# Kernel tuning notes

Measured on AMD Instinct MI355X. Metric: run time of the kernel, lower is better.

## Reference

```python
import jax, jax.numpy as jnp
from jax import lax
import numpy as np

D_MODEL = 1024
BATCH = 4
SEQ = 4096
DEPTH = 2

GRID_W = 64
CTX_LEN = 256
N_MIXERS = 2
D_FF = 2816
NORM_EPS = 1e-6
CONV_W = 4
CONV_LEFT = CONV_W // 2
D_RNN = 1024
LRU_HEADS = 4
LRU_BW = D_RNN // LRU_HEADS
LRU_C = 8.0
DN_HEADS = 8
DN_DK = 128
DN_DV = 128
DN_CHUNK = 64
DN_QK = DN_HEADS * DN_DK
DN_VW = DN_HEADS * DN_DV
DN_QKV = 2 * DN_QK + DN_VW
DN_PROJ = DN_QKV + DN_VW + 4 * DN_HEADS


F32 = jnp.float32


def rms_norm(x, g):
    xf = x.astype(F32)
    y = xf * lax.rsqrt(jnp.mean(xf * xf, axis=-1, keepdims=True) + NORM_EPS)
    return (y * g.astype(F32)).astype(x.dtype)


def l2norm(x):
    xf = x.astype(F32)
    return xf * lax.rsqrt(jnp.sum(xf * xf, axis=-1, keepdims=True) + NORM_EPS)


def adaln(x, g, m):
    return rms_norm(x, g) * (1.0 + m[:, 1]) + m[:, 0]


def swiglu(h, w_in, w_out):
    gu = h @ w_in
    return (jax.nn.silu(gu[..., :D_FF]) * gu[..., D_FF:]) @ w_out


def centred_conv(u, w, b=None):
    t = u.shape[1]
    up = jnp.pad(u, ((0, 0), (CONV_LEFT, CONV_W - 1 - CONV_LEFT), (0, 0)))
    out = up[:, 0:t] * w[0]
    for j in range(1, CONV_W):
        out = out + up[:, j:j + t] * w[j]
    if b is not None:
        out = out + b
    return out


def to_col_major(h, rows):
    b, s, d = h.shape
    return h.reshape(b, rows, GRID_W, d).transpose(0, 2, 1, 3).reshape(b, s, d)


def from_col_major(h, rows):
    b, s, d = h.shape
    return h.reshape(b, GRID_W, rows, d).transpose(0, 2, 1, 3).reshape(b, s, d)


def linear_scan(a, b, h0):
    b = b.at[:, 0].add(a[:, 0] * h0)

    def combine(l, r):
        return (l[0] * r[0], r[0] * l[1] + r[1])

    _, h = lax.associative_scan(combine, (a, b), axis=1)
    return h


def lru_dir_gates(u, w_gate, b_gate, lam):
    bsz, t, _ = u.shape
    gates = jnp.einsum('bthi,ghij->gbthj', u.reshape(bsz, t, LRU_HEADS, LRU_BW), w_gate)
    gates = jax.nn.sigmoid((gates.reshape(2, bsz, t, D_RNN) + b_gate[:, None, None, :]).astype(F32))
    log_a = -LRU_C * gates[0] * jax.nn.softplus(-lam.astype(F32))
    a = jnp.exp(log_a)
    bterm = jnp.sqrt(-jnp.expm1(2.0 * log_a)) * gates[1] * u.astype(F32)
    return a, bterm


def lru_bidir(u, w_gate, b_gate, lam, h0_f, h0_b):
    a_f, b_f = lru_dir_gates(u, w_gate[0], b_gate[0], lam[0])
    h_f = linear_scan(a_f, b_f, h0_f)
    a_b, b_b = lru_dir_gates(jnp.flip(u, 1), w_gate[1], b_gate[1], lam[1])
    h_b_rev = linear_scan(a_b, b_b, h0_b)
    return h_f + jnp.flip(h_b_rev, 1), h_f[:, -1], h_b_rev[:, -1]


def rglru_mixer(h_lat, h_ctx, w_in, conv_w, conv_b, w_gate, b_gate, lam, w_out, ctx_out):
    def branch_in(h):
        p = h @ w_in
        return p[..., :D_RNN], centred_conv(p[..., D_RNN:], conv_w, conv_b)

    def readout(y, r):
        return (jax.nn.gelu(y.astype(F32)) * r) @ w_out

    y_c, u_c = branch_in(h_ctx)
    h0 = jnp.zeros((h_ctx.shape[0], D_RNN), F32)
    r_c, s_f, s_b = lru_bidir(u_c, w_gate, b_gate, lam, h0, h0)
    y_l, u_l = branch_in(h_lat)
    r_l, _, _ = lru_bidir(u_l, w_gate, b_gate, lam, s_f, s_b)
    out = readout(y_l, r_l).astype(h_lat.dtype)
    out_c = readout(y_c, r_c).astype(h_ctx.dtype) if ctx_out else None
    return out, out_c


def chunk_gated_delta(q, k, v, g, beta, s0):
    bsz, t, h, _ = q.shape
    dv = v.shape[-1]
    c = DN_CHUNK
    n = t // c

    def chunks(a):
        a = a.reshape((bsz, n, c, h) + a.shape[3:])
        return jnp.moveaxis(jnp.moveaxis(a, 1, 0), 3, 2)

    q, k, v = (chunks(a.astype(F32)) for a in (q, k, v))
    g = chunks(g.astype(F32))
    beta = chunks(beta.astype(F32))
    g_cum = jnp.cumsum(g, axis=-1)
    idx = jnp.arange(c)
    incl = idx[:, None] >= idx[None, :]
    strict = idx[:, None] > idx[None, :]
    decay = jnp.exp(jnp.where(incl, g_cum[..., :, None] - g_cum[..., None, :], -jnp.inf))
    kb = k * beta[..., None]
    a_mat = jnp.where(strict, jnp.einsum('nbhcd,nbhed->nbhce', kb, k) * decay, 0.0) + jnp.eye(c, dtype=F32)
    rhs = jnp.concatenate([v * beta[..., None], kb * jnp.exp(g_cum)[..., None]], axis=-1)
    sol = lax.linalg.triangular_solve(a_mat, rhs, left_side=True, lower=True, unit_diagonal=True)
    u, w = sol[..., :dv], sol[..., dv:]
    qk = jnp.einsum('nbhcd,nbhed->nbhce', q, k) * decay
    q_dec = q * jnp.exp(g_cum)[..., None]
    k_dec = k * jnp.exp(g_cum[..., -1:] - g_cum)[..., None]
    g_tot = jnp.exp(g_cum[..., -1])

    def step(s, inp):
        qk_c, qd_c, kd_c, u_c, w_c, gt_c = inp
        v_new = u_c - jnp.einsum('bhcd,bhde->bhce', w_c, s)
        o = jnp.einsum('bhcd,bhde->bhce', qd_c, s) + jnp.einsum('bhce,bhef->bhcf', qk_c, v_new)
        s = s * gt_c[..., None, None] + jnp.einsum('bhcd,bhce->bhde', kd_c, v_new)
        return s, o

    s_fin, o = lax.scan(step, s0, (qk, q_dec, k_dec, u, w, g_tot))
    o = o.transpose(1, 0, 3, 2, 4).reshape(bsz, t, h, dv)
    return o, s_fin


def dn_inputs(h, w_in, conv_w, a_log, dt_bias):
    bsz, t, _ = h.shape
    proj = h @ w_in
    qkv = jax.nn.silu(centred_conv(proj[..., :DN_QKV], conv_w))
    q = l2norm(qkv[..., :DN_QK].reshape(bsz, t, DN_HEADS, DN_DK)) * (DN_DK ** -0.5)
    k = l2norm(qkv[..., DN_QK:2 * DN_QK].reshape(bsz, t, DN_HEADS, DN_DK))
    v = qkv[..., 2 * DN_QK:].reshape(bsz, t, DN_HEADS, DN_DV).astype(F32)
    z = proj[..., DN_QKV:DN_QKV + DN_VW].reshape(bsz, t, DN_HEADS, DN_DV)
    ab = proj[..., DN_QKV + DN_VW:].astype(F32).reshape(bsz, t, 2, 2, DN_HEADS)
    g = -jnp.exp(a_log.astype(F32)) * jax.nn.softplus(ab[:, :, 0] + dt_bias.astype(F32))
    beta = jax.nn.sigmoid(ab[:, :, 1])
    return q, k, v, z, g, beta


def dn_bidir(q, k, v, g, beta, s0_f, s0_b):
    o_f, s_f = chunk_gated_delta(q, k, v, g[:, :, 0], beta[:, :, 0], s0_f)
    fl = lambda a: jnp.flip(a, 1)
    o_b, s_b = chunk_gated_delta(fl(q), fl(k), fl(v), fl(g[:, :, 1]), fl(beta[:, :, 1]), s0_b)
    return o_f + fl(o_b), s_f, s_b


def deltanet_mixer(h_lat, h_ctx, w_in, conv_w, a_log, dt_bias, g_norm, w_out, ctx_out):
    def readout(o, z):
        y = rms_norm(o, g_norm) * jax.nn.silu(z.astype(F32))
        return y.reshape(o.shape[0], o.shape[1], DN_VW) @ w_out

    qc, kc, vc, zc, gc, bc = dn_inputs(h_ctx, w_in, conv_w, a_log, dt_bias)
    s0 = jnp.zeros((h_ctx.shape[0], DN_HEADS, DN_DK, DN_DV), F32)
    oc, s_f, s_b = dn_bidir(qc, kc, vc, gc, bc, s0, s0)
    q, k, v, z, g, beta = dn_inputs(h_lat, w_in, conv_w, a_log, dt_bias)
    o, _, _ = dn_bidir(q, k, v, g, beta, s_f, s_b)
    out = readout(o, z).astype(h_lat.dtype)
    out_c = readout(oc, zc).astype(h_ctx.dtype) if ctx_out else None
    return out, out_c


def setup_inputs(seed: int = 0) -> dict:
    key = jax.random.key(seed)
    ks = jax.random.split(key, 24)
    n_a = (DEPTH + 1) // 2
    n_b = DEPTH // 2
    nrm = lambda k, shape, fan_in, gain=1.0: gain * jax.random.normal(k, shape, F32) * (fan_in ** -0.5)
    a_base = jax.random.uniform(ks[13], (n_a, 2, D_RNN), F32, 0.9, 0.999) ** (1.0 / LRU_C)
    dt = jnp.exp(jax.random.uniform(ks[17], (n_b, 2, DN_HEADS), F32, np.log(1e-3), np.log(1e-1)))
    return {
        "x": jax.random.normal(ks[0], (BATCH, SEQ, D_MODEL), F32),
        "c": jax.random.normal(ks[1], (BATCH, D_MODEL), F32),
        "ctx": jax.random.normal(ks[2], (BATCH, CTX_LEN, D_MODEL), F32),
        "c_ctx": jax.random.normal(ks[3], (D_MODEL,), F32),
        "w_ada": nrm(ks[4], (DEPTH, D_MODEL, 9 * D_MODEL), D_MODEL, 0.5),
        "b_ada": 0.02 * jax.random.normal(ks[5], (DEPTH, 9 * D_MODEL), F32),
        "g_sub": 1.0 + 0.05 * jax.random.normal(ks[6], (DEPTH, 3, D_MODEL), F32),
        "ffn_w_in": nrm(ks[7], (DEPTH, 2, D_MODEL, 2 * D_FF), D_MODEL),
        "ffn_w_out": nrm(ks[8], (DEPTH, 2, D_FF, D_MODEL), D_FF),
        "lru_w_in": nrm(ks[9], (n_a, D_MODEL, 2 * D_RNN), D_MODEL),
        "lru_conv_w": nrm(ks[10], (n_a, CONV_W, D_RNN), CONV_W),
        "lru_conv_b": 0.02 * jax.random.normal(ks[11], (n_a, D_RNN), F32),
        "lru_w_gate": nrm(ks[12], (n_a, 2, 2, LRU_HEADS, LRU_BW, LRU_BW), LRU_BW),
        "lru_b_gate": 0.02 * jax.random.normal(ks[14], (n_a, 2, 2, D_RNN), F32),
        "lru_lambda": jnp.log(a_base) - jnp.log1p(-a_base),
        "lru_w_out": nrm(ks[15], (n_a, D_RNN, D_MODEL), D_RNN),
        "dn_w_in": nrm(ks[16], (n_b, D_MODEL, DN_PROJ), D_MODEL),
        "dn_conv_w": nrm(ks[18], (n_b, CONV_W, DN_QKV), CONV_W),
        "dn_a_log": jnp.log(jax.random.uniform(ks[19], (n_b, 2, DN_HEADS), F32, 1.0, 16.0)),
        "dn_dt_bias": dt + jnp.log(-jnp.expm1(-dt)),
        "dn_g_norm": 1.0 + 0.05 * jax.random.normal(ks[20], (n_b, DN_DV), F32),
        "dn_w_out": nrm(ks[21], (n_b, DN_VW, D_MODEL), DN_VW),
        "g_final": 1.0 + 0.05 * jax.random.normal(ks[22], (D_MODEL,), F32),
    }


def reference(x, c, ctx, c_ctx, w_ada, b_ada, g_sub, ffn_w_in, ffn_w_out,
              lru_w_in, lru_conv_w, lru_conv_b, lru_w_gate, lru_b_gate, lru_lambda, lru_w_out,
              dn_w_in, dn_conv_w, dn_a_log, dn_dt_bias, dn_g_norm, dn_w_out, g_final):
    bsz, seq, d = x.shape
    rows = seq // GRID_W
    c_silu = jax.nn.silu(c)
    cc_silu = jax.nn.silu(c_ctx)[None]
    xc = ctx
    for i in range(DEPTH):
        last = i == DEPTH - 1
        j = i // N_MIXERS
        m = (c_silu @ w_ada[i] + b_ada[i]).reshape(bsz, 3, 3, 1, d)
        mc = (cc_silu @ w_ada[i] + b_ada[i]).reshape(1, 3, 3, 1, d)
        x = x + 0.5 * m[:, 0, 2] * swiglu(adaln(x, g_sub[i, 0], m[:, 0]), ffn_w_in[i, 0], ffn_w_out[i, 0])
        xc = xc + 0.5 * mc[:, 0, 2] * swiglu(adaln(xc, g_sub[i, 0], mc[:, 0]), ffn_w_in[i, 0], ffn_w_out[i, 0])
        h = adaln(x, g_sub[i, 1], m[:, 1])
        hc = adaln(xc, g_sub[i, 1], mc[:, 1])
        if i % N_MIXERS == 0:
            o, oc = rglru_mixer(h, hc, lru_w_in[j], lru_conv_w[j], lru_conv_b[j], lru_w_gate[j],
                                lru_b_gate[j], lru_lambda[j], lru_w_out[j], not last)
        else:
            o, oc = deltanet_mixer(to_col_major(h, rows), hc, dn_w_in[j], dn_conv_w[j], dn_a_log[j],
                                   dn_dt_bias[j], dn_g_norm[j], dn_w_out[j], not last)
            o = from_col_major(o, rows)
        x = x + m[:, 1, 2] * o
        x = x + 0.5 * m[:, 2, 2] * swiglu(adaln(x, g_sub[i, 2], m[:, 2]), ffn_w_in[i, 1], ffn_w_out[i, 1])
        if not last:
            xc = xc + mc[:, 1, 2] * oc
            xc = xc + 0.5 * mc[:, 2, 2] * swiglu(adaln(xc, g_sub[i, 2], mc[:, 2]), ffn_w_in[i, 1], ffn_w_out[i, 1])
    return rms_norm(x, g_final)
```

## Files before the change

### kernel.hip

```cpp
#include <hip/hip_runtime.h>
#include <cstdio>
#include <cstdint>

#ifndef MK_PER_PHASE
#define MK_PER_PHASE 0
#endif

#define LAS __attribute__((address_space(3)))
typedef unsigned short bf16_t;
typedef short bf16x8 __attribute__((ext_vector_type(8)));
typedef float f32x4 __attribute__((ext_vector_type(4)));
typedef float f32x2 __attribute__((ext_vector_type(2)));
typedef unsigned u32x4 __attribute__((ext_vector_type(4)));
typedef unsigned u32x2 __attribute__((ext_vector_type(2)));

constexpr int D = 1024, NB = 4, SEQ = 4096, CTXL = 256, DFF = 2816;
constexpr int ML = NB * SEQ, MC = NB * CTXL, MT = ML + MC;
constexpr int NQ = MT / 64;
constexpr int MODL = 5 * 9 * D;
constexpr int DNP = 4128, DNPP = 4352;
constexpr float EPS = 1e-6f;

constexpr size_t MiB = 1u << 20;
constexpr size_t WS_CTL = 0, CTL_ZERO_BYTES = 2 * MiB;
// ... 530 lines not shown
        carry[o] = st; st = agga[o] * st + aggb[o];
    }
}
typedef float f32x16 __attribute__((ext_vector_type(16)));
__device__ __forceinline__ int kperm(int s, int hh, int j) { return 16 * s + 8 * (j >> 2) + 4 * hh + (j & 3); }
__device__ __forceinline__ int crow(int reg, int hh) { return (reg & 3) + 8 * (reg >> 2) + 4 * hh; }
__device__ __forceinline__ size_t dn_frag_off(int q, int h, int seg, int f, int l) {
    return ((size_t)(64 * q + 4 * f + (l >> 4)) * 3072 + seg * 1024 + h * 128) * 2 + (size_t)(l & 15) * 16;
}
__device__ __forceinline__ bf16x8 pack8(const f32x16& v, int s) {
    u32x4 w; w.x = pg8::cvt_pk_bf16(v[8 * s + 0], v[8 * s + 1]); w.y = pg8::cvt_pk_bf16(v[8 * s + 2], v[8 * s + 3]); w.z = pg8::cvt_pk_bf16(v[8 * s + 4], v[8 * s + 5]); w.w = pg8::cvt_pk_bf16(v[8 * s + 6], v[8 * s + 7]);
    return __builtin_bit_cast(bf16x8, w);
}
#define MFMA32(a, b, c) __builtin_amdgcn_mfma_f32_32x32x16_bf16((a), (b), (c), 0, 0, 0)

constexpr int PL_KS = 0, PL_QS = 17408, PL_VS = 34816, PL_AP = 0, PL_KK = 52224, PL_QK = 68864, PL_TS = 85504, PL_GC = 103936, PL_BETA = 104448, PL_G = 104960;
__device__ __forceinline__ void p_dn_prep(const Frame& F, unsigned char* ws, const float* cw, const float* a_log, const float* dt_bias) {
    bf16_t* QKV = (bf16_t*)(ws + WS_QKV); const bf16_t* HALO = (const bf16_t*)(ws + WS_HALO); const float* AB = (const float*)(ws + WS_AB);
    const int tid = F.tid, lane = F.lane, wave = F.wave;
    LAS bf16_t* Ks = (LAS bf16_t*)(F.lds + PL_KS); LAS bf16_t* Qs = (LAS bf16_t*)(F.lds + PL_QS); LAS bf16_t* Vs = (LAS bf16_t*)(F.lds + PL_VS);
    LAS float* Ap = (LAS float*)(F.lds + PL_AP); LAS float* KKs = (LAS float*)(F.lds + PL_KK); LAS float* QKs = (LAS float*)(F.lds + PL_QK);
    LAS bf16_t* Ts = (LAS bf16_t*)(F.lds + PL_TS); LAS float* gcb = (LAS float*)(F.lds + PL_GC); LAS float* betab = (LAS float*)(F.lds + PL_BETA); LAS float* Gs = (LAS float*)(F.lds + PL_G);
    for (int it = F.vcu; it < NQ * 8; it += F.G) {
        const int q = it >> 3, h = it & 7;
        int cpos, nch; if (q < 256) { cpos = q & 63; nch = 64; } else { cpos = (q - 256) & 3; nch = 4; }
#ifndef PREP_SKIP
#define PREP_SKIP 0
#endif
        if (!(PREP_SKIP & 1)) {
            const int tok = tid >> 3, c0 = (tid & 7) * 16;
#pragma unroll
            for (int seg = 0; seg < 3; ++seg) {
                float x[16];
#pragma unroll
                for (int i = 0; i < 16; ++i) x[i] = 0.f;
#pragma unroll
                for (int j = 0; j < 4; ++j) {
                    const int tt = tok + j - 2; const bf16_t* rp = nullptr;
                    if (tt >= 0 && tt < 64) rp = QKV + (size_t)(64 * q + tt) * 3072;
                    else if (tt < 0) { if (cpos > 0) rp = HALO + ((size_t)(q - 1) * 3 + (tt + 3)) * 3072; }
                    else { if (cpos + 1 < nch) rp = HALO + ((size_t)(q + 1) * 3 + 0) * 3072; }
                    if (rp) { const u32x4 w0 = *(const u32x4*)(rp + seg * 1024 + h * 128 + c0), w1 = *(const u32x4*)(rp + seg * 1024 + h * 128 + c0 + 8);
                        const float* cwj = cw + j * 3072 + seg * 1024 + h * 128 + c0;
                        x[0] += bflo(w0.x) * cwj[0]; x[1] += bfhi(w0.x) * cwj[1]; x[2] += bflo(w0.y) * cwj[2]; x[3] += bfhi(w0.y) * cwj[3];
                        x[4] += bflo(w0.z) * cwj[4]; x[5] += bfhi(w0.z) * cwj[5]; x[6] += bflo(w0.w) * cwj[6]; x[7] += bfhi(w0.w) * cwj[7];
                        x[8] += bflo(w1.x) * cwj[8]; x[9] += bfhi(w1.x) * cwj[9]; x[10] += bflo(w1.y) * cwj[10]; x[11] += bfhi(w1.y) * cwj[11];
                        x[12] += bflo(w1.z) * cwj[12]; x[13] += bfhi(w1.z) * cwj[13]; x[14] += bflo(w1.w) * cwj[14]; x[15] += bfhi(w1.w) * cwj[15]; }
                }
                float ss = 0.f;
#pragma unroll
                for (int i = 0; i < 16; ++i) { x[i] = x[i] * fsigmoid_(x[i]); ss += x[i] * x[i]; }
                float sc = 1.0f;
                if (seg < 2) { ss += __shfl_xor(ss, 1); ss += __shfl_xor(ss, 2); ss += __shfl_xor(ss, 4); sc = (seg == 0 ? 0.08838834764831845f : 1.0f) / sqrtf(ss + EPS); }
                u32x4 o0, o1;
                o0.x = pk2(x[0] * sc, x[1] * sc); o0.y = pk2(x[2] * sc, x[3] * sc); o0.z = pk2(x[4] * sc, x[5] * sc); o0.w = pk2(x[6] * sc, x[7] * sc);
                o1.x = pk2(x[8] * sc, x[9] * sc); o1.y = pk2(x[10] * sc, x[11] * sc); o1.z = pk2(x[12] * sc, x[13] * sc); o1.w = pk2(x[14] * sc, x[15] * sc);
                LAS bf16_t* dst = (seg == 0 ? Qs : (seg == 1 ? Ks : Vs)) + tok * 136 + c0;
                *(LAS u32x4*)dst = o0; *(LAS u32x4*)(dst + 8) = o1;
            }
            if (tid < 128) {
                const int dir = tid >> 6, n = tid & 63; const float* abr = AB + (size_t)(64 * q + n) * 32;
                const float g = -expf(a_log[dir * 8 + h]) * softplusf_(abr[dir * 8 + h] + dt_bias[dir * 8 + h]);
                const float bet = sigmoidf_(abr[16 + dir * 8 + h]);
                float c = g;
#pragma unroll
                for (int d = 1; d < 64; d <<= 1) { const float o = dir == 0 ? __shfl_up(c, d, 64) : __shfl_down(c, d, 64); if (dir == 0 ? (n >= d) : (n + d < 64)) c += o; }
                gcb[dir * 64 + n] = c; betab[dir * 64 + n] = bet;
                if (n == (dir == 0 ? 63 : 0)) Gs[dir] = c;
            }
        }
        __syncthreads();
        if (!(PREP_SKIP & 2)) {
            const int r = lane & 31, hh = lane >> 5, mi = (wave >> 1) & 1, mj = wave & 1;
            const LAS bf16_t* Xa = (wave < 4 ? Ks : Qs) + (32 * mi + r) * 136 + 8 * hh; const LAS bf16_t* Xb = Ks + (32 * mj + r) * 136 + 8 * hh;
            f32x16 acc;
#pragma unroll
            for (int i = 0; i < 16; ++i) acc[i] = 0.f;
#pragma unroll
            for (int ks = 0; ks < 8; ++ks) { const bf16x8 a = *(const LAS bf16x8*)(Xa + 16 * ks), b = *(const LAS bf16x8*)(Xb + 16 * ks); acc = MFMA32(a, b, acc); }
            LAS float* dst = (wave < 4 ? KKs : QKs) + 32 * mj + r;
#pragma unroll
            for (int reg = 0; reg < 16; ++reg) dst[(32 * mi + crow(reg, hh)) * 65] = acc[reg];
#pragma unroll 1
            for (int e = 0; e < 6; ++e) {
                const int idx = tid + 512 * e, f = idx >> 6, l = idx & 63, fr_ = l & 31, fh = l >> 5; u32x4 w; int seg, ff;
                if (f < 32) { ff = f & 15; seg = f < 16 ? 1 : 0; const int mt = ff >> 3, t = (ff >> 1) & 3, s2 = ff & 1;
                    const LAS bf16_t* src = (f < 16 ? Ks : Qs) + (32 * mt + fr_) * 136 + 32 * t + 16 * s2 + 4 * fh;
                    const u32x2 lo = *(const LAS u32x2*)src, hi = *(const LAS u32x2*)(src + 8); w.x = lo.x; w.y = lo.y; w.z = hi.x; w.w = hi.y; }
                else { ff = f - 32; seg = 2; const int t = ff >> 2, mt = (ff >> 1) & 1, s2 = ff & 1; unsigned short v8[8];
#pragma unroll
                    for (int j = 0; j < 8; ++j) v8[j] = Ks[(32 * mt + kperm(s2, fh, j)) * 136 + 32 * t + fr_];
                    w.x = v8[0] | ((unsigned)v8[1] << 16); w.y = v8[2] | ((unsigned)v8[3] << 16); w.z = v8[4] | ((unsigned)v8[5] << 16); w.w = v8[6] | ((unsigned)v8[7] << 16); }
                *(u32x4*)((unsigned char*)QKV + dn_frag_off(q, h, seg, ff, l)) = w;
            }
            { const int blk = wave, dvq = blk >> 1, mt = blk & 1, c = lane & 31; unsigned short v16[16];
#pragma unroll
                for (int reg = 0; reg < 16; ++reg) v16[reg] = Vs[(32 * mt + crow(reg, hh)) * 136 + 32 * dvq + c];
                u32x4 w0, w1; w0.x = v16[0] | ((unsigned)v16[1] << 16); w0.y = v16[2] | ((unsigned)v16[3] << 16); w0.z = v16[4] | ((unsigned)v16[5] << 16); w0.w = v16[6] | ((unsigned)v16[7] << 16);
                w1.x = v16[8] | ((unsigned)v16[9] << 16); w1.y = v16[10] | ((unsigned)v16[11] << 16); w1.z = v16[12] | ((unsigned)v16[13] << 16); w1.w = v16[14] | ((unsigned)v16[15] << 16);
                u32x4* vp = (u32x4*)(ws + WS_VC + ((size_t)(it * 4 + dvq) * 2 + mt) * 2048 + lane * 32); vp[0] = w0; vp[1] = w1; }
        }
        __syncthreads();
        if (!(PREP_SKIP & 4)) {
#pragma unroll 2
            for (int e = 0; e < 16; ++e) { const int idx = tid + 512 * e, dir = idx >> 12, ip = (idx >> 6) & 63, jp = idx & 63, n = dir ? 63 - ip : ip, m = dir ? 63 - jp : jp;
                Ap[idx] = jp < ip ? betab[dir * 64 + n] * KKs[n * 65 + m] * fexp_(gcb[dir * 64 + n] - gcb[dir * 64 + m]) : 0.f; }
#pragma unroll 1
            for (int e = 0; e < 2; ++e) { const int idx = tid + 512 * e; if (idx < 768) { const int dir = idx / 384, rem = idx % 384, fb = rem >> 6, l = rem & 63, blk = fb >> 1, s2 = fb & 1, fr_ = l & 31, fh = l >> 5;
                const int mi = blk == 0 ? 0 : (blk == 1 ? 1 : (dir == 0 ? 1 : 0)), mj = blk == 0 ? 0 : (blk == 1 ? 1 : (dir == 0 ? 0 : 1));
                const int n = 32 * mi + fr_; float pv[8];
#pragma unroll
                for (int j = 0; j < 8; ++j) { const int m = 32 * mj + kperm(s2, fh, j); const bool ok = dir == 0 ? (m <= n) : (m >= n);
                    pv[j] = ok ? QKs[n * 65 + m] * fexp_(gcb[dir * 64 + n] - gcb[dir * 64 + m]) : 0.f; }
                u32x4 w; w.x = pk2(pv[0], pv[1]); w.y = pk2(pv[2], pv[3]); w.z = pk2(pv[4], pv[5]); w.w = pk2(pv[6], pv[7]);
                *(u32x4*)(ws + WS_P + ((size_t)(it * 2 + dir) * 6 + fb) * 1024 + l * 16) = w; } }
            if (tid < 128) { const int dir = tid >> 6, n = tid & 63; float* rec = (float*)(ws + WS_GC + (size_t)(it * 2 + dir) * 1024);
                rec[n] = gcb[dir * 64 + n]; rec[64 + n] = betab[dir * 64 + n]; if (n == 0) rec[128] = Gs[dir]; }
        }
        __syncthreads();
        if (!(PREP_SKIP & 8) && wave < 2) {
            const LAS float* Arow = Ap + wave * 4096; float Tc[64];
#pragma unroll
            for (int i = 0; i < 64; ++i) {
                f32x4 av = {(i == lane) ? 1.f : 0.f, 0.f, 0.f, 0.f};
#pragma unroll
                for (int j4 = 0; j4 < (i + 3) / 4; ++j4) { const f32x4 a = *(const LAS f32x4*)(Arow + i * 64 + 4 * j4);
                    av[0] -= a[0] * Tc[4 * j4]; if (4 * j4 + 1 < i) av[1] -= a[1] * Tc[4 * j4 + 1]; if (4 * j4 + 2 < i) av[2] -= a[2] * Tc[4 * j4 + 2]; if (4 * j4 + 3 < i) av[3] -= a[3] * Tc[4 * j4 + 3]; }
                Tc[i] = (av[0] + av[1]) + (av[2] + av[3]);
            }
            const int m = wave ? 63 - lane : lane;
#pragma unroll
            for (int i = 0; i < 64; ++i) { const int n = wave ? 63 - i : i; Ts[(wave * 64 + n) * 72 + m] = (bf16_t)f2bf(Tc[i]); }
        }
        __syncthreads();
        {
#pragma unroll 1
            for (int e = 0; e < 2; ++e) { const int idx = tid + 512 * e; if (idx < 768) { const int dir = idx / 384, rem = idx % 384, fb = rem >> 6, l = rem & 63, blk = fb >> 1, s2 = fb & 1, fr_ = l & 31, fh = l >> 5;
                const int mi = blk == 0 ? 0 : (blk == 1 ? 1 : (dir == 0 ? 1 : 0)), mj = blk == 0 ? 0 : (blk == 1 ? 1 : (dir == 0 ? 0 : 1));
                const LAS bf16_t* src = Ts + (dir * 64 + 32 * mi + fr_) * 72 + 32 * mj + 16 * s2 + 4 * fh;
                const u32x2 lo = *(const LAS u32x2*)src, hi = *(const LAS u32x2*)(src + 8); u32x4 w; w.x = lo.x; w.y = lo.y; w.z = hi.x; w.w = hi.y;
                *(u32x4*)(ws + WS_T + ((size_t)(it * 2 + dir) * 6 + fb) * 1024 + l * 16) = w; } }
        }
        __syncthreads();
    }
}

constexpr int CH_BUF = 62464;
template <int VAR> __device__ __forceinline__ void p_dn_chain(const Frame& F, const unsigned char* ws, bf16_t* O) {
    const int lane = F.lane, wave = F.wave, hh = lane >> 5;
    for (int item = blockIdx.x; item < 64; item += F.G) {
        const int b = item >> 4, h = (item >> 1) & 7, dir = item & 1, dvq = wave & 3;
        f32x16 S[4];
#pragma unroll
        for (int t = 0; t < 4; ++t)
#pragma unroll
            for (int i = 0; i < 16; ++i) S[t][i] = 0.f;
        u32x4 Vn_[2][2], Vc_[2][2];
#define CH_Q(n) ((n) < 4 ? 256 + 4 * b + (dir ? 3 - (n) : (n)) : 64 * b + (dir ? 63 - ((n) - 4) : (n) - 4))
#define CH_ISSUE(n, bufi) do { const int q_ = CH_Q(n); const size_t it2_ = (size_t)(q_ * 8 + h) * 2 + dir; \
            for (int f = wave; f < 61; f += 8) { const unsigned char* srcu_; unsigned lo_; \
                if (f < 48) { const int seg_ = f < 16 ? 1 : (f < 32 ? 0 : 2); srcu_ = ws + WS_QKV + ((size_t)(64 * q_ + 4 * (f & 15)) * 3072 + seg_ * 1024 + h * 128) * 2; lo_ = lane_qkv; } \
                else if (f < 54) { srcu_ = ws + WS_T + (it2_ * 6 + (f - 48)) * 1024; lo_ = lane16; } \
                else if (f < 60) { srcu_ = ws + WS_P + (it2_ * 6 + (f - 54)) * 1024; lo_ = lane16; } \
                else { srcu_ = ws + WS_GC + it2_ * 1024; lo_ = lane16; } \
                __builtin_amdgcn_global_load_lds((const unsigned*)(srcu_ + lo_), (LAS unsigned*)(F.lds + (bufi) * CH_BUF + f * 1024), 16, 0, 0); } \
            if (wave < 4) { const unsigned char* vu_ = ws + WS_VC + ((size_t)((q_ * 8 + h) * 4 + dvq) * 2) * 2048; \
                Vn_[0][0] = *(const u32x4*)(vu_ + lane32); Vn_[0][1] = *(const u32x4*)(vu_ + lane32 + 16); Vn_[1][0] = *(const u32x4*)(vu_ + lane32 + 2048); Vn_[1][1] = *(const u32x4*)(vu_ + lane32 + 2064); } } while (0)
        const unsigned lane_qkv = (unsigned)((lane >> 4) * 6144 + (lane & 15) * 16), lane16 = (unsigned)lane * 16u, lane32 = (unsigned)lane * 32u;
        CH_ISSUE(0, 0);
        for (int n = 0; n < 68; ++n) {
            const int buf = n & 1;
            asm volatile("s_waitcnt vmcnt(0)" ::: "memory");
            __syncthreads();
            Vc_[0][0] = Vn_[0][0]; Vc_[0][1] = Vn_[0][1]; Vc_[1][0] = Vn_[1][0]; Vc_[1][1] = Vn_[1][1];
            if (n + 1 < 68 && !(VAR & 2)) CH_ISSUE(n + 1, buf ^ 1);
            if (wave < 4 && !(VAR & 4)) {
                const LAS unsigned char* B = F.lds + buf * CH_BUF;
#define CH_FRAG(f) (*(const LAS bf16x8*)(B + (f) * 1024 + lane * 16))
#define CH_EA(i) ((((((i) >> 2) & 1) * 4 + ((i) >> 3)) * 2 + (((i) >> 1) & 1)) + (((i) & 1) ? 16 : 0))
#define CH_E(i) ((i) < 32 ? CH_EA(i) : ((i) < 44 ? 48 + ((i) - 32) : 32 + ((i) - 44)))
#define CH_LD(i) do { if ((i) < 60) ring[(i) % 4] = CH_FRAG(CH_E(i)); } while (0)
                bf16x8 ring[4];
#pragma unroll
                for (int i = 0; i < 4; ++i) CH_LD(i);
                const LAS float* gcp = (const LAS float*)(B + 60 * 1024); const float G = gcp[128];
                f32x16 KS[2], QS[2];
#pragma unroll
                for (int mt = 0; mt < 2; ++mt)
#pragma unroll
                    for (int i = 0; i < 16; ++i) { KS[mt][i] = 0.f; QS[mt][i] = 0.f; }
#pragma unroll
                for (int t = 0; t < 4; ++t) {
                    bf16x8 Sb[2]; Sb[0] = pack8(S[t], 0); Sb[1] = pack8(S[t], 1);
#pragma unroll
                    for (int k = 0; k < 8; ++k) { const int i = 8 * t + k, mt = (k >> 2) & 1, s = (k >> 1) & 1;
                        if (k & 1) QS[mt] = MFMA32(ring[i % 4], Sb[s], QS[mt]); else KS[mt] = MFMA32(ring[i % 4], Sb[s], KS[mt]);
                        CH_LD(i + 4); __builtin_amdgcn_sched_barrier(0); }
                }
#pragma unroll
                for (int mt = 0; mt < 2; ++mt)
#pragma unroll
                    for (int g4 = 0; g4 < 4; ++g4) { const f32x4 gv = *(const LAS f32x4*)(gcp + 32 * mt + 8 * g4 + 4 * hh), bv = *(const LAS f32x4*)(gcp + 64 + 32 * mt + 8 * g4 + 4 * hh);
                        const unsigned w0 = Vc_[mt][g4 >> 1][(g4 & 1) * 2], w1 = Vc_[mt][g4 >> 1][(g4 & 1) * 2 + 1]; const float vv[4] = {bflo(w0), bfhi(w0), bflo(w1), bfhi(w1)};
#pragma unroll
                        for (int i = 0; i < 4; ++i) { const float eg = fexp_(gv[i]); KS[mt][4 * g4 + i] = bv[i] * (vv[i] - eg * KS[mt][4 * g4 + i]); QS[mt][4 * g4 + i] *= eg; } }
                f32x16 VN[2];
#pragma unroll
                for (int mt = 0; mt < 2; ++mt)
#pragma unroll
                    for (int i = 0; i < 16; ++i) VN[mt][i] = 0.f;
                {
                    bf16x8 Rb[2][2];
#pragma unroll
                    for (int mt = 0; mt < 2; ++mt) { Rb[mt][0] = pack8(KS[mt], 0); Rb[mt][1] = pack8(KS[mt], 1); }
#pragma unroll
                    for (int i = 32; i < 38; ++i) { const int blk = (i - 32) >> 1, s = (i - 32) & 1;
                        if (blk == 0) VN[0] = MFMA32(ring[i % 4], Rb[0][s], VN[0]);
                        else if (blk == 1) VN[1] = MFMA32(ring[i % 4], Rb[1][s], VN[1]);
                        else { if (dir == 0) VN[1] = MFMA32(ring[i % 4], Rb[0][s], VN[1]); else VN[0] = MFMA32(ring[i % 4], Rb[1][s], VN[0]); }
                        CH_LD(i + 4); __builtin_amdgcn_sched_barrier(0); }
// ... 1 lines not shown
                {
                    bf16x8 Vb[2][2];
#pragma unroll
                    for (int mt = 0; mt < 2; ++mt) { Vb[mt][0] = pack8(VN[mt], 0); Vb[mt][1] = pack8(VN[mt], 1); }
#pragma unroll
                    for (int i = 38; i < 44; ++i) { const int blk = (i - 38) >> 1, s = (i - 38) & 1;
                        if (blk == 0) QS[0] = MFMA32(ring[i % 4], Vb[0][s], QS[0]);
                        else if (blk == 1) QS[1] = MFMA32(ring[i % 4], Vb[1][s], QS[1]);
                        else { if (dir == 0) QS[1] = MFMA32(ring[i % 4], Vb[0][s], QS[1]); else QS[0] = MFMA32(ring[i % 4], Vb[1][s], QS[0]); }
                        CH_LD(i + 4); __builtin_amdgcn_sched_barrier(0); }
                }
                bf16x8 Wb[2][2];
#pragma unroll
                for (int mt = 0; mt < 2; ++mt) {
#pragma unroll
                    for (int g4 = 0; g4 < 4; ++g4) { const f32x4 gv = *(const LAS f32x4*)(gcp + 32 * mt + 8 * g4 + 4 * hh);
#pragma unroll
                        for (int i = 0; i < 4; ++i) VN[mt][4 * g4 + i] *= fexp_(G - gv[i]); }
                    Wb[mt][0] = pack8(VN[mt], 0); Wb[mt][1] = pack8(VN[mt], 1); }
                {
                    const float eG = fexp_(G);
#pragma unroll
                    for (int t = 0; t < 4; ++t)
#pragma unroll
                        for (int i = 0; i < 16; ++i) S[t][i] *= eG;
#pragma unroll
                    for (int i = 44; i < 60; ++i) { const int j = i - 44, t = j >> 2, mt = (j >> 1) & 1, s = j & 1;
                        S[t] = MFMA32(ring[i % 4], Wb[mt][s], S[t]);
                        CH_LD(i + 4); __builtin_amdgcn_sched_barrier(0); }
                }
                if (n >= 4 && !(VAR & 1)) {
                    LAS bf16_t* ot = (LAS bf16_t*)(F.lds + 2 * CH_BUF + wave * 4096);
#pragma unroll
                    for (int mt = 0; mt < 2; ++mt)
#pragma unroll
                        for (int reg = 0; reg < 16; ++reg) ot[(32 * mt + crow(reg, hh)) * 32 + (lane & 31)] = (bf16_t)f2bf(QS[mt][reg]);
                    LDS_WAIT();
                    const int c = dir ? 63 - (n - 4) : n - 4; unsigned char* obu = (unsigned char*)(O + (size_t)dir * ML * D + ((size_t)b * SEQ + c) * D + h * 128 + dvq * 32);
                    const unsigned olane = (unsigned)((lane & 3) * 16 + (lane >> 2) * (64 * D * 2));
#pragma unroll
                    for (int k = 0; k < 4; ++k) { const int tok = (lane >> 2) + 16 * k; const u32x4 w = *(const LAS u32x4*)(ot + tok * 32 + (lane & 3) * 8); *(u32x4*)(obu + olane + (unsigned)k * (16u * 64u * D * 2u)) = w; }
                }
#undef CH_LD
#undef CH_E
#undef CH_EA
#undef CH_FRAG
            }
        }
#undef CH_ISSUE
#undef CH_Q
        asm volatile("s_waitcnt vmcnt(0)" ::: "memory");
        __syncthreads();
    }
}
__device__ __forceinline__ void p_dn_ro(const Frame& F, const bf16_t* O, const bf16_t* Z, const float* gn, bf16_t* RO) {
    const int gw = F.vcu * NWAVES + F.wave, NGW = F.G * NWAVES;
    for (int r = gw; r < ML; r += NGW) {
        const int s = r & (SEQ - 1), sr = (r & ~(SEQ - 1)) + ((s & 63) << 6) + (s >> 6);
        const u32x4* of4 = (const u32x4*)(O + (size_t)r * D + F.lane * 16); const u32x4* ob4 = (const u32x4*)(O + (size_t)ML * D + (size_t)r * D + F.lane * 16);
        float v[16]; float ss = 0.f;
#pragma unroll
        for (int j = 0; j < 2; ++j) { const u32x4 a = of4[j], b = ob4[j];
            v[8 * j + 0] = bflo(a.x) + bflo(b.x); v[8 * j + 1] = bfhi(a.x) + bfhi(b.x); v[8 * j + 2] = bflo(a.y) + bflo(b.y); v[8 * j + 3] = bfhi(a.y) + bfhi(b.y);
// ... 66 lines not shown
    if (IN(8)) { for (int rp = 0; rp < REP(8); ++rp) p_lru_carry(F, (const float*)(ws + WS_AGGA), (const float*)(ws + WS_AGGB), (float*)(ws + WS_CARRY)); } SEAM(8);
    if (IN(9)) { pg8::Gemm g{(const bf16_t*)(ws + WS_U), (const bf16_t*)(ws + WS_WLG), MT, 4096, 256, D, 4, 256}; pg8::StaticOrder S; S.init(MT, 4096, F.G, bid, REP(9));
        pg8::EpiGates<1> E{(const bf16_t*)(ws + WS_U), (const bf16_t*)(ws + WS_Y), XN, args.in[13], (const float*)(ws + WS_SP8), (float*)(ws + WS_AGGA), (float*)(ws + WS_AGGB), (const float*)(ws + WS_CARRY)};
        pg8::gemm_phase<pg8::EpiGates<1>, pg8::StaticOrder>(F.lds, g, S, E); } SEAM(9);
    if (IN(10)) { pg8::Gemm g{XN, (const bf16_t*)(ws + WS_WLO), MT, D, D, D, 0, D}; pg8::ResidOrder S; S.init(MT, D, F.G, bid, REP(10));
        pg8::EpiResid E{XL, XC, XL, XC, MOD + 0 * MODL + 5 * D, 1.0f, (float*)(ws + WS_PART)}; pg8::gemm_phase<pg8::EpiResid, pg8::ResidOrder>(F.lds, g, S, E); } SEAM(10);
    PH_NORM(11, XL, XC, MT, 0, 2, 4)
    PH_FFN1(12, 1, MT)
    PH_FFN2(13, 1, MT, XL, XC, MOD + 0 * MODL + 8 * D)
    PH_NORM(14, XL, XC, MT, 1, 0, 11)
    PH_FFN1(15, 2, MT)
    PH_FFN2(16, 2, MT, XL, XC, MOD + 1 * MODL + 2 * D)
    PH_NORM(17, XL, XC, MT, 1, 1, 11)
    if (IN(18)) { pg8::Gemm g{XN, (const bf16_t*)(ws + WS_WDIN), MT, DNPP, D, D, 0, D}; pg8::StaticOrder S; S.init(MT, DNPP, F.G, bid, REP(18));
        pg8::EpiDnIn E{(bf16_t*)(ws + WS_QKV), (bf16_t*)(ws + WS_Z), (float*)(ws + WS_AB), (bf16_t*)(ws + WS_HALO)}; pg8::gemm_phase<pg8::EpiDnIn, pg8::StaticOrder>(F.lds, g, S, E); } SEAM(18);
    if (IN(19)) { p_dn_prep(F, ws, args.in[17], args.in[18], args.in[19]); } SEAM(19);
    #ifndef MK_CHVAR
#define MK_CHVAR 0
#endif
    if (IN(20)) { p_dn_chain<0>(F, ws, (bf16_t*)(ws + WS_O)); if (REP(20) > 1) p_dn_chain<MK_CHVAR>(F, ws, (bf16_t*)(ws + WS_O)); } SEAM(20);
    if (IN(21)) { for (int rp = 0; rp < REP(21); ++rp) p_dn_ro(F, (const bf16_t*)(ws + WS_O), (const bf16_t*)(ws + WS_Z), args.in[20], (bf16_t*)(ws + WS_RO2)); } SEAM(21);
    if (IN(22)) { pg8::Gemm g{(const bf16_t*)(ws + WS_RO2), (const bf16_t*)(ws + WS_WDO), ML, D, D, D, 0, D}; pg8::StaticOrder S; S.init(ML, D, F.G, bid, REP(22));
        pg8::EpiResid E{XL, XC, XL, XC, MOD + 1 * MODL + 5 * D, 1.0f, (float*)(ws + WS_PART)}; pg8::gemm_phase<pg8::EpiResid, pg8::StaticOrder>(F.lds, g, S, E); } SEAM(22);
    PH_NORM(23, XL, XC, ML, 1, 2, 0)
    PH_FFN1(24, 3, ML)
    PH_FFN2(25, 3, ML, XL, XC, MOD + 1 * MODL + 8 * D)
    if (IN(26)) { p_final(F, XL, args.in[22]); }
#undef IN
#undef SEAM
#undef PH_FFN1
#undef PH_FFN2
// ... 26 lines not shown
```

Measured before the change: 2.839 ms.

## Prefetch DeltaNet prep inputs via async LDS DMA and restructure chain scan

The DeltaNet prep phase now prefetches the next item's QKV and halo rows into LDS with global_load_lds during the triangular solve, replacing direct global reads in the conv step. The triangular inverse becomes a column-oriented forward substitution with double-buffered LDS loads, and beta is folded into T. Gate exponentials are precomputed once in prep rather than per chain step. The chain phase moves fragment loads to waves 4-7 and defers each output write-back by one step to overlap stores with compute. These changes add LDS footprint and more complex synchronisation, which raises the risk of subtle ordering bugs.

```diff
diff --git a/kernel.hip b/kernel.hip
--- a/kernel.hip
+++ b/kernel.hip
@@ -568,21 +568,28 @@
 }
 #define MFMA32(a, b, c) __builtin_amdgcn_mfma_f32_32x32x16_bf16((a), (b), (c), 0, 0, 0)
 
-constexpr int PL_KS = 0, PL_QS = 17408, PL_VS = 34816, PL_AP = 0, PL_KK = 52224, PL_QK = 68864, PL_TS = 85504, PL_GC = 103936, PL_BETA = 104448, PL_G = 104960;
-__device__ __forceinline__ void p_dn_prep(const Frame& F, unsigned char* ws, const float* cw, const float* a_log, const float* dt_bias) {
+constexpr int PL_KS = 0, PL_QS = 17408, PL_VS = 34816, PL_AP = 0, PL_RAW = 52224, PL_KK = 52224, PL_QK = 68864, PL_GC = 103936, PL_BETA = 104448, PL_G = 104960, PL_TS = 105472;
+template <int PV> __device__ __forceinline__ void p_dn_prep(const Frame& F, unsigned char* ws, const float* cw, const float* a_log, const float* dt_bias) {
     bf16_t* QKV = (bf16_t*)(ws + WS_QKV); const bf16_t* HALO = (const bf16_t*)(ws + WS_HALO); const float* AB = (const float*)(ws + WS_AB);
     const int tid = F.tid, lane = F.lane, wave = F.wave;
     LAS bf16_t* Ks = (LAS bf16_t*)(F.lds + PL_KS); LAS bf16_t* Qs = (LAS bf16_t*)(F.lds + PL_QS); LAS bf16_t* Vs = (LAS bf16_t*)(F.lds + PL_VS);
     LAS float* Ap = (LAS float*)(F.lds + PL_AP); LAS float* KKs = (LAS float*)(F.lds + PL_KK); LAS float* QKs = (LAS float*)(F.lds + PL_QK);
     LAS bf16_t* Ts = (LAS bf16_t*)(F.lds + PL_TS); LAS float* gcb = (LAS float*)(F.lds + PL_GC); LAS float* betab = (LAS float*)(F.lds + PL_BETA); LAS float* Gs = (LAS float*)(F.lds + PL_G);
+#define PREP_DMA(itn) do { const int qn_ = (itn) >> 3, hn_ = (itn) & 7; int cp_, nc_; if (qn_ < 256) { cp_ = qn_ & 63; nc_ = 64; } else { cp_ = (qn_ - 256) & 3; nc_ = 4; } \
+        for (int pc_ = wave * 64; pc_ < 3216; pc_ += 512) { const int p_ = pc_ + lane; if (p_ < 3216) { const int rr_ = p_ / 48, wi_ = (p_ % 48) * 16, sg_ = wi_ >> 8, of_ = wi_ & 255, tt_ = rr_ - 2; const unsigned char* src_ = nullptr; \
+            if (tt_ >= 0 && tt_ < 64) src_ = (const unsigned char*)QKV + ((size_t)(64 * qn_ + tt_) * 3072 + sg_ * 1024 + hn_ * 128) * 2 + of_; \
+            else if (tt_ < 0) { if (cp_ > 0) src_ = (const unsigned char*)HALO + (((size_t)(qn_ - 1) * 3 + (tt_ + 3)) * 3072 + sg_ * 1024 + hn_ * 128) * 2 + of_; } \
+            else { if (cp_ + 1 < nc_) src_ = (const unsigned char*)HALO + (((size_t)(qn_ + 1) * 3) * 3072 + sg_ * 1024 + hn_ * 128) * 2 + of_; } \
+            if (src_) __builtin_amdgcn_global_load_lds((const unsigned*)src_, (LAS unsigned*)(F.lds + PL_RAW + pc_ * 16), 16, 0, 0); } } } while (0)
+    if (F.vcu < NQ * 8) PREP_DMA(F.vcu);
     for (int it = F.vcu; it < NQ * 8; it += F.G) {
         const int q = it >> 3, h = it & 7;
         int cpos, nch; if (q < 256) { cpos = q & 63; nch = 64; } else { cpos = (q - 256) & 3; nch = 4; }
-#ifndef PREP_SKIP
-#define PREP_SKIP 0
-#endif
-        if (!(PREP_SKIP & 1)) {
+        asm volatile("s_waitcnt vmcnt(0)" ::: "memory");
+        __syncthreads();
+        if (!(PV & 1)) {
             const int tok = tid >> 3, c0 = (tid & 7) * 16;
+            const LAS unsigned char* raw = F.lds + PL_RAW;
 #pragma unroll
             for (int seg = 0; seg < 3; ++seg) {
                 float x[16];
@@ -590,11 +597,9 @@
                 for (int i = 0; i < 16; ++i) x[i] = 0.f;
 #pragma unroll
                 for (int j = 0; j < 4; ++j) {
-                    const int tt = tok + j - 2; const bf16_t* rp = nullptr;
-                    if (tt >= 0 && tt < 64) rp = QKV + (size_t)(64 * q + tt) * 3072;
-                    else if (tt < 0) { if (cpos > 0) rp = HALO + ((size_t)(q - 1) * 3 + (tt + 3)) * 3072; }
-                    else { if (cpos + 1 < nch) rp = HALO + ((size_t)(q + 1) * 3 + 0) * 3072; }
-                    if (rp) { const u32x4 w0 = *(const u32x4*)(rp + seg * 1024 + h * 128 + c0), w1 = *(const u32x4*)(rp + seg * 1024 + h * 128 + c0 + 8);
+                    const int rr = tok + j;
+                    const bool ok = !((cpos == 0 && rr < 2) || (cpos + 1 == nch && rr == 66));
+                    if (ok) { const u32x4 w0 = *(const LAS u32x4*)(raw + rr * 768 + seg * 256 + c0 * 2), w1 = *(const LAS u32x4*)(raw + rr * 768 + seg * 256 + c0 * 2 + 16);
                         const float* cwj = cw + j * 3072 + seg * 1024 + h * 128 + c0;
                         x[0] += bflo(w0.x) * cwj[0]; x[1] += bfhi(w0.x) * cwj[1]; x[2] += bflo(w0.y) * cwj[2]; x[3] += bfhi(w0.y) * cwj[3];
                         x[4] += bflo(w0.z) * cwj[4]; x[5] += bfhi(w0.z) * cwj[5]; x[6] += bflo(w0.w) * cwj[6]; x[7] += bfhi(w0.w) * cwj[7];
@@ -624,7 +629,7 @@
             }
         }
         __syncthreads();
-        if (!(PREP_SKIP & 2)) {
+        if (!(PV & 2)) {
             const int r = lane & 31, hh = lane >> 5, mi = (wave >> 1) & 1, mj = wave & 1;
             const LAS bf16_t* Xa = (wave < 4 ? Ks : Qs) + (32 * mi + r) * 136 + 8 * hh; const LAS bf16_t* Xb = Ks + (32 * mj + r) * 136 + 8 * hh;
             f32x16 acc;
@@ -645,20 +650,20 @@
 #pragma unroll
                     for (int j = 0; j < 8; ++j) v8[j] = Ks[(32 * mt + kperm(s2, fh, j)) * 136 + 32 * t + fr_];
                     w.x = v8[0] | ((unsigned)v8[1] << 16); w.y = v8[2] | ((unsigned)v8[3] << 16); w.z = v8[4] | ((unsigned)v8[5] << 16); w.w = v8[6] | ((unsigned)v8[7] << 16); }
-                *(u32x4*)((unsigned char*)QKV + dn_frag_off(q, h, seg, ff, l)) = w;
+                if (!(PV & 16)) *(u32x4*)((unsigned char*)QKV + dn_frag_off(q, h, seg, ff, l)) = w;
             }
             { const int blk = wave, dvq = blk >> 1, mt = blk & 1, c = lane & 31; unsigned short v16[16];
 #pragma unroll
                 for (int reg = 0; reg < 16; ++reg) v16[reg] = Vs[(32 * mt + crow(reg, hh)) * 136 + 32 * dvq + c];
                 u32x4 w0, w1; w0.x = v16[0] | ((unsigned)v16[1] << 16); w0.y = v16[2] | ((unsigned)v16[3] << 16); w0.z = v16[4] | ((unsigned)v16[5] << 16); w0.w = v16[6] | ((unsigned)v16[7] << 16);
                 w1.x = v16[8] | ((unsigned)v16[9] << 16); w1.y = v16[10] | ((unsigned)v16[11] << 16); w1.z = v16[12] | ((unsigned)v16[13] << 16); w1.w = v16[14] | ((unsigned)v16[15] << 16);
-                u32x4* vp = (u32x4*)(ws + WS_VC + ((size_t)(it * 4 + dvq) * 2 + mt) * 2048 + lane * 32); vp[0] = w0; vp[1] = w1; }
+                u32x4* vp = (u32x4*)(ws + WS_VC + ((size_t)(it * 4 + dvq) * 2 + mt) * 2048 + lane * 32); if (!(PV & 16)) { vp[0] = w0; vp[1] = w1; } }
         }
         __syncthreads();
-        if (!(PREP_SKIP & 4)) {
+        if (!(PV & 4)) {
 #pragma unroll 2
             for (int e = 0; e < 16; ++e) { const int idx = tid + 512 * e, dir = idx >> 12, ip = (idx >> 6) & 63, jp = idx & 63, n = dir ? 63 - ip : ip, m = dir ? 63 - jp : jp;
-                Ap[idx] = jp < ip ? betab[dir * 64 + n] * KKs[n * 65 + m] * fexp_(gcb[dir * 64 + n] - gcb[dir * 64 + m]) : 0.f; }
+                Ap[dir * 4096 + jp * 64 + ip] = jp < ip ? betab[dir * 64 + n] * KKs[n * 65 + m] * fexp_(gcb[dir * 64 + n] - gcb[dir * 64 + m]) : 0.f; }
 #pragma unroll 1
             for (int e = 0; e < 2; ++e) { const int idx = tid + 512 * e; if (idx < 768) { const int dir = idx / 384, rem = idx % 384, fb = rem >> 6, l = rem & 63, blk = fb >> 1, s2 = fb & 1, fr_ = l & 31, fh = l >> 5;
                 const int mi = blk == 0 ? 0 : (blk == 1 ? 1 : (dir == 0 ? 1 : 0)), mj = blk == 0 ? 0 : (blk == 1 ? 1 : (dir == 0 ? 0 : 1));
@@ -667,24 +672,29 @@
                 for (int j = 0; j < 8; ++j) { const int m = 32 * mj + kperm(s2, fh, j); const bool ok = dir == 0 ? (m <= n) : (m >= n);
                     pv[j] = ok ? QKs[n * 65 + m] * fexp_(gcb[dir * 64 + n] - gcb[dir * 64 + m]) : 0.f; }
                 u32x4 w; w.x = pk2(pv[0], pv[1]); w.y = pk2(pv[2], pv[3]); w.z = pk2(pv[4], pv[5]); w.w = pk2(pv[6], pv[7]);
-                *(u32x4*)(ws + WS_P + ((size_t)(it * 2 + dir) * 6 + fb) * 1024 + l * 16) = w; } }
-            if (tid < 128) { const int dir = tid >> 6, n = tid & 63; float* rec = (float*)(ws + WS_GC + (size_t)(it * 2 + dir) * 1024);
-                rec[n] = gcb[dir * 64 + n]; rec[64 + n] = betab[dir * 64 + n]; if (n == 0) rec[128] = Gs[dir]; }
+                if (!(PV & 16)) *(u32x4*)(ws + WS_P + ((size_t)(it * 2 + dir) * 6 + fb) * 1024 + l * 16) = w; } }
+            if (tid < 128 && !(PV & 16)) { const int dir = tid >> 6, n = tid & 63; float* rec = (float*)(ws + WS_GC + (size_t)(it * 2 + dir) * 1024);
+                rec[n] = fexp_(gcb[dir * 64 + n]); rec[64 + n] = fexp_(Gs[dir] - gcb[dir * 64 + n]); if (n == 0) rec[128] = fexp_(Gs[dir]); }
         }
         __syncthreads();
-        if (!(PREP_SKIP & 8) && wave < 2) {
-            const LAS float* Arow = Ap + wave * 4096; float Tc[64];
-#pragma unroll
-            for (int i = 0; i < 64; ++i) {
-                f32x4 av = {(i == lane) ? 1.f : 0.f, 0.f, 0.f, 0.f};
-#pragma unroll
-                for (int j4 = 0; j4 < (i + 3) / 4; ++j4) { const f32x4 a = *(const LAS f32x4*)(Arow + i * 64 + 4 * j4);
-                    av[0] -= a[0] * Tc[4 * j4]; if (4 * j4 + 1 < i) av[1] -= a[1] * Tc[4 * j4 + 1]; if (4 * j4 + 2 < i) av[2] -= a[2] * Tc[4 * j4 + 2]; if (4 * j4 + 3 < i) av[3] -= a[3] * Tc[4 * j4 + 3]; }
-                Tc[i] = (av[0] + av[1]) + (av[2] + av[3]);
-            }
-            const int m = wave ? 63 - lane : lane;
-#pragma unroll
-            for (int i = 0; i < 64; ++i) { const int n = wave ? 63 - i : i; Ts[(wave * 64 + n) * 72 + m] = (bf16_t)f2bf(Tc[i]); }
+        if (it + F.G < NQ * 8) PREP_DMA(it + F.G);
+        if (!(PV & 8) && wave < 2) {
+            const LAS float* Acol = Ap + wave * 4096; float Tc[64];
+#pragma unroll
+            for (int i = 0; i < 64; ++i) Tc[i] = (i == lane) ? 1.f : 0.f;
+            f32x4 hb[2][8];
+#define PREP_HLOAD(k, bi) do { const int col_ = (k) >> 1, hf_ = (k) & 1; if (col_ < 63) { _Pragma("unroll") for (int g = 0; g < 8; ++g) { const int gg = hf_ * 8 + g; \
+                if (gg >= (col_ + 1) / 4) hb[bi][g] = *(const LAS f32x4*)(Acol + col_ * 64 + 4 * gg); } } } while (0)
+#define PREP_HFMA(k, bi) do { const int col_ = (k) >> 1, hf_ = (k) & 1; const float tj_ = Tc[col_]; _Pragma("unroll") for (int g = 0; g < 8; ++g) { const int gg = hf_ * 8 + g; \
+                if (gg >= (col_ + 1) / 4) { _Pragma("unroll") for (int ii = 0; ii < 4; ++ii) if (4 * gg + ii > col_) Tc[4 * gg + ii] -= hb[bi][g][ii] * tj_; } } } while (0)
+            PREP_HLOAD(0, 0);
+#pragma clang loop unroll(full)
+            for (int j = 0; j < 63; ++j) { PREP_HLOAD(2 * j + 1, 1); PREP_HFMA(2 * j, 0); PREP_HLOAD(2 * j + 2, 0); PREP_HFMA(2 * j + 1, 1); }
+#undef PREP_HLOAD
+#undef PREP_HFMA
+            const int m = wave ? 63 - lane : lane; const float bm = betab[wave * 64 + m];
+#pragma unroll
+            for (int i = 0; i < 64; ++i) { const int n = wave ? 63 - i : i; Ts[(wave * 64 + n) * 72 + m] = (bf16_t)f2bf(Tc[i] * bm); }
         }
         __syncthreads();
         {
@@ -693,7 +703,7 @@
                 const int mi = blk == 0 ? 0 : (blk == 1 ? 1 : (dir == 0 ? 1 : 0)), mj = blk == 0 ? 0 : (blk == 1 ? 1 : (dir == 0 ? 0 : 1));
                 const LAS bf16_t* src = Ts + (dir * 64 + 32 * mi + fr_) * 72 + 32 * mj + 16 * s2 + 4 * fh;
                 const u32x2 lo = *(const LAS u32x2*)src, hi = *(const LAS u32x2*)(src + 8); u32x4 w; w.x = lo.x; w.y = lo.y; w.z = hi.x; w.w = hi.y;
-                *(u32x4*)(ws + WS_T + ((size_t)(it * 2 + dir) * 6 + fb) * 1024 + l * 16) = w; } }
+                if (!(PV & 16)) *(u32x4*)(ws + WS_T + ((size_t)(it * 2 + dir) * 6 + fb) * 1024 + l * 16) = w; } }
         }
         __syncthreads();
     }
@@ -711,8 +721,8 @@
             for (int i = 0; i < 16; ++i) S[t][i] = 0.f;
         u32x4 Vn_[2][2], Vc_[2][2];
 #define CH_Q(n) ((n) < 4 ? 256 + 4 * b + (dir ? 3 - (n) : (n)) : 64 * b + (dir ? 63 - ((n) - 4) : (n) - 4))
-#define CH_ISSUE(n, bufi) do { const int q_ = CH_Q(n); const size_t it2_ = (size_t)(q_ * 8 + h) * 2 + dir; \
-            for (int f = wave; f < 61; f += 8) { const unsigned char* srcu_; unsigned lo_; \
+#define CH_ISSUE(n, bufi) do { const int q_ = (VAR & 8) ? CH_Q(0) : CH_Q(n); const size_t it2_ = (size_t)(q_ * 8 + h) * 2 + dir; \
+            if (wave >= 4) for (int f = wave - 4; f < 61; f += 4) { const unsigned char* srcu_; unsigned lo_; \
                 if (f < 48) { const int seg_ = f < 16 ? 1 : (f < 32 ? 0 : 2); srcu_ = ws + WS_QKV + ((size_t)(64 * q_ + 4 * (f & 15)) * 3072 + seg_ * 1024 + h * 128) * 2; lo_ = lane_qkv; } \
                 else if (f < 54) { srcu_ = ws + WS_T + (it2_ * 6 + (f - 48)) * 1024; lo_ = lane16; } \
                 else if (f < 60) { srcu_ = ws + WS_P + (it2_ * 6 + (f - 54)) * 1024; lo_ = lane16; } \
@@ -721,6 +731,9 @@
             if (wave < 4) { const unsigned char* vu_ = ws + WS_VC + ((size_t)((q_ * 8 + h) * 4 + dvq) * 2) * 2048; \
                 Vn_[0][0] = *(const u32x4*)(vu_ + lane32); Vn_[0][1] = *(const u32x4*)(vu_ + lane32 + 16); Vn_[1][0] = *(const u32x4*)(vu_ + lane32 + 2048); Vn_[1][1] = *(const u32x4*)(vu_ + lane32 + 2064); } } while (0)
         const unsigned lane_qkv = (unsigned)((lane >> 4) * 6144 + (lane & 15) * 16), lane16 = (unsigned)lane * 16u, lane32 = (unsigned)lane * 32u;
+#define CH_FLUSH(np) do { const LAS bf16_t* ot_ = (const LAS bf16_t*)(F.lds + 2 * CH_BUF + wave * 4096); const int c_ = dir ? 63 - ((np) - 4) : (np) - 4; \
+            unsigned char* obu_ = (unsigned char*)(O + (size_t)dir * ML * D + ((size_t)b * SEQ + c_) * D + h * 128 + dvq * 32); const unsigned ol_ = (unsigned)((lane & 3) * 16 + (lane >> 2) * (64 * D * 2)); \
+            _Pragma("unroll") for (int k = 0; k < 4; ++k) { const u32x4 w_ = *(const LAS u32x4*)(ot_ + ((lane >> 2) + 16 * k) * 32 + (lane & 3) * 8); *(u32x4*)(obu_ + ol_ + (unsigned)k * (16u * 64u * D * 2u)) = w_; } } while (0)
         CH_ISSUE(0, 0);
         for (int n = 0; n < 68; ++n) {
             const int buf = n & 1;
@@ -728,6 +741,7 @@
             __syncthreads();
             Vc_[0][0] = Vn_[0][0]; Vc_[0][1] = Vn_[0][1]; Vc_[1][0] = Vn_[1][0]; Vc_[1][1] = Vn_[1][1];
             if (n + 1 < 68 && !(VAR & 2)) CH_ISSUE(n + 1, buf ^ 1);
+            if (wave < 4 && n >= 5 && !(VAR & 1)) CH_FLUSH(n - 1);
             if (wave < 4 && !(VAR & 4)) {
                 const LAS unsigned char* B = F.lds + buf * CH_BUF;
 #define CH_FRAG(f) (*(const LAS bf16x8*)(B + (f) * 1024 + lane * 16))
@@ -737,7 +751,7 @@
                 bf16x8 ring[4];
 #pragma unroll
                 for (int i = 0; i < 4; ++i) CH_LD(i);
-                const LAS float* gcp = (const LAS float*)(B + 60 * 1024); const float G = gcp[128];
+                const LAS float* gcp = (const LAS float*)(B + 60 * 1024); const float eG = gcp[128];
                 f32x16 KS[2], QS[2];
 #pragma unroll
                 for (int mt = 0; mt < 2; ++mt)
@@ -754,10 +768,10 @@
 #pragma unroll
                 for (int mt = 0; mt < 2; ++mt)
 #pragma unroll
-                    for (int g4 = 0; g4 < 4; ++g4) { const f32x4 gv = *(const LAS f32x4*)(gcp + 32 * mt + 8 * g4 + 4 * hh), bv = *(const LAS f32x4*)(gcp + 64 + 32 * mt + 8 * g4 + 4 * hh);
+                    for (int g4 = 0; g4 < 4; ++g4) { const f32x4 ev = *(const LAS f32x4*)(gcp + 32 * mt + 8 * g4 + 4 * hh);
                         const unsigned w0 = Vc_[mt][g4 >> 1][(g4 & 1) * 2], w1 = Vc_[mt][g4 >> 1][(g4 & 1) * 2 + 1]; const float vv[4] = {bflo(w0), bfhi(w0), bflo(w1), bfhi(w1)};
 #pragma unroll
-                        for (int i = 0; i < 4; ++i) { const float eg = fexp_(gv[i]); KS[mt][4 * g4 + i] = bv[i] * (vv[i] - eg * KS[mt][4 * g4 + i]); QS[mt][4 * g4 + i] *= eg; } }
+                        for (int i = 0; i < 4; ++i) { KS[mt][4 * g4 + i] = vv[i] - ev[i] * KS[mt][4 * g4 + i]; QS[mt][4 * g4 + i] *= ev[i]; } }
                 f32x16 VN[2];
 #pragma unroll
                 for (int mt = 0; mt < 2; ++mt)
@@ -789,12 +803,11 @@
 #pragma unroll
                 for (int mt = 0; mt < 2; ++mt) {
 #pragma unroll
-                    for (int g4 = 0; g4 < 4; ++g4) { const f32x4 gv = *(const LAS f32x4*)(gcp + 32 * mt + 8 * g4 + 4 * hh);
-#pragma unroll
-                        for (int i = 0; i < 4; ++i) VN[mt][4 * g4 + i] *= fexp_(G - gv[i]); }
+                    for (int g4 = 0; g4 < 4; ++g4) { const f32x4 wv = *(const LAS f32x4*)(gcp + 64 + 32 * mt + 8 * g4 + 4 * hh);
+#pragma unroll
+                        for (int i = 0; i < 4; ++i) VN[mt][4 * g4 + i] *= wv[i]; }
                     Wb[mt][0] = pack8(VN[mt], 0); Wb[mt][1] = pack8(VN[mt], 1); }
                 {
-                    const float eG = fexp_(G);
 #pragma unroll
                     for (int t = 0; t < 4; ++t)
 #pragma unroll
@@ -810,11 +823,6 @@
                     for (int mt = 0; mt < 2; ++mt)
 #pragma unroll
                         for (int reg = 0; reg < 16; ++reg) ot[(32 * mt + crow(reg, hh)) * 32 + (lane & 31)] = (bf16_t)f2bf(QS[mt][reg]);
-                    LDS_WAIT();
-                    const int c = dir ? 63 - (n - 4) : n - 4; unsigned char* obu = (unsigned char*)(O + (size_t)dir * ML * D + ((size_t)b * SEQ + c) * D + h * 128 + dvq * 32);
-                    const unsigned olane = (unsigned)((lane & 3) * 16 + (lane >> 2) * (64 * D * 2));
-#pragma unroll
-                    for (int k = 0; k < 4; ++k) { const int tok = (lane >> 2) + 16 * k; const u32x4 w = *(const LAS u32x4*)(ot + tok * 32 + (lane & 3) * 8); *(u32x4*)(obu + olane + (unsigned)k * (16u * 64u * D * 2u)) = w; }
                 }
 #undef CH_LD
 #undef CH_E
@@ -822,6 +830,8 @@
 #undef CH_FRAG
             }
         }
+        if (wave < 4 && !(VAR & 1)) CH_FLUSH(67);
+#undef CH_FLUSH
 #undef CH_ISSUE
 #undef CH_Q
         asm volatile("s_waitcnt vmcnt(0)" ::: "memory");
@@ -918,7 +928,10 @@
     PH_NORM(17, XL, XC, MT, 1, 1, 11)
     if (IN(18)) { pg8::Gemm g{XN, (const bf16_t*)(ws + WS_WDIN), MT, DNPP, D, D, 0, D}; pg8::StaticOrder S; S.init(MT, DNPP, F.G, bid, REP(18));
         pg8::EpiDnIn E{(bf16_t*)(ws + WS_QKV), (bf16_t*)(ws + WS_Z), (float*)(ws + WS_AB), (bf16_t*)(ws + WS_HALO)}; pg8::gemm_phase<pg8::EpiDnIn, pg8::StaticOrder>(F.lds, g, S, E); } SEAM(18);
-    if (IN(19)) { p_dn_prep(F, ws, args.in[17], args.in[18], args.in[19]); } SEAM(19);
+    #ifndef MK_PVAR
+#define MK_PVAR 0
+#endif
+    if (IN(19)) { p_dn_prep<0>(F, ws, args.in[17], args.in[18], args.in[19]); if (REP(19) > 1) p_dn_prep<16 | MK_PVAR>(F, ws, args.in[17], args.in[18], args.in[19]); } SEAM(19);
     #ifndef MK_CHVAR
 #define MK_CHVAR 0
 #endif
```

Result: faster. 2.626 ms (-7.5%).
